# Kernel optimization log

Measured on AMD Instinct MI355X. Metric: run time of the kernel, lower is better.

## Reference

```python
import math
import jax, jax.numpy as jnp
from jax import lax
import numpy as np


D_MODEL = 1024
BATCH = 1
SEQ = 16384
DEPTH = 1
DEC_BATCH = 16
DEC_SEQ = 32
PAST_LEN = 4096

CHUNK = 64
Q_BLOCK = 128
N_MEM = 256
EPS = 1e-6
NEG_INF = -1e30
MLA_HEADS = 8
MLA_Q_RANK = 384
MLA_KV_RANK = 256
MLA_NOPE = 64
MLA_ROPE = 32
MLA_V = 64
MLA_THETA = 10000.0
MLA_SCALE = (MLA_NOPE + MLA_ROPE) ** -0.5
DIFF_HEADS = 8
DIFF_DC = 32
DIFF_V = 2 * DIFF_DC
DIFF_ROT = DIFF_DC // 4
ROPE_THETA = 500000.0
DIFF_SCALE = DIFF_DC ** -0.5
MEM_HEADS = 4
MEM_DH = 128
MEM_SCALE = MEM_DH ** -0.5
D_FF = 4 * D_MODEL
N_BRANCH = 3
DIFF_QK_W = DIFF_HEADS * 2 * DIFF_DC
DIFF_V_W = DIFF_HEADS * DIFF_V
MEM_W = MEM_HEADS * MEM_DH
MLA_O_W = MLA_HEADS * MLA_V
IN_SIZES = (MLA_Q_RANK, MLA_KV_RANK, MLA_ROPE, DIFF_QK_W, DIFF_QK_W, DIFF_V_W, MEM_W)
IN_SPLIT_POINTS = tuple(int(v) for v in np.cumsum(IN_SIZES)[:-1])
IN_WIDTH = int(sum(IN_SIZES))


def rmsnorm(x, g):
    xf = x.astype(jnp.float32)
    y = xf * lax.rsqrt(jnp.mean(xf * xf, axis=-1, keepdims=True) + EPS)
    return (y * g.astype(jnp.float32)).astype(x.dtype)


def rope(x, pos, rot_dim, theta):
    half = rot_dim // 2
    inv = jnp.power(jnp.float32(theta), -jnp.arange(half, dtype=jnp.float32) * (2.0 / rot_dim))
    ang = pos.astype(jnp.float32)[:, None] * inv[None, :]
    shape = (1, pos.shape[0]) + (1,) * (x.ndim - 3) + (half,)
    c = jnp.cos(ang).reshape(shape)
    s = jnp.sin(ang).reshape(shape)
    xf = x.astype(jnp.float32)
    x1 = xf[..., :half]
    x2 = xf[..., half:rot_dim]
    out = jnp.concatenate([x1 * c - x2 * s, x2 * c + x1 * s, xf[..., rot_dim:]], axis=-1)
    return out.astype(x.dtype)


def sweep_queries(fn, q_args, q_pos):
    t = q_pos.shape[0]
    if t <= Q_BLOCK or t % Q_BLOCK != 0:
        return fn(q_args, q_pos)
    nb = t // Q_BLOCK

    def to_blocks(a):
        return jnp.moveaxis(a.reshape((a.shape[0], nb, Q_BLOCK) + a.shape[2:]), 1, 0)

    def from_blocks(o):
        return jnp.moveaxis(o, 0, 1).reshape((o.shape[1], t) + o.shape[3:])

    blocks = jax.tree_util.tree_map(to_blocks, q_args)
    outs = lax.map(lambda bp: fn(bp[0], bp[1]), (blocks, q_pos.reshape(nb, Q_BLOCK)))
    return jax.tree_util.tree_map(from_blocks, outs)


def memory_kv(mem, norm_g, w_k, w_v):
    b, m, _ = mem.shape
    mn = rmsnorm(mem, norm_g)
    k = jnp.einsum('bmd,de->bme', mn, w_k).reshape(b, m, MEM_HEADS, MEM_DH)
    v = jnp.einsum('bmd,de->bme', mn, w_v).reshape(b, m, MEM_HEADS, MEM_DH)
    return k, v


def layer_forward(x, pos, past, mem_k, mem_v, p, lam_init):
    b, t, _ = x.shape
    f32 = jnp.float32
    xn = rmsnorm(x, p['pre_mix_g'])
    proj = jnp.einsum('btd,de->bte', xn, p['w_in'])
    cq, ckv, kr, dq, dk, dv, mq = jnp.split(proj, IN_SPLIT_POINTS, axis=-1)

    q = jnp.einsum('btr,re->bte', rmsnorm(cq, p['mla_q_norm_g']), p['mla_w_uq'])
    q = q.reshape(b, t, MLA_HEADS, MLA_NOPE + MLA_ROPE)
    q_nope = q[..., :MLA_NOPE]
    q_rope = rope(q[..., MLA_NOPE:], pos, MLA_ROPE, MLA_THETA)
    ckv_new = rmsnorm(ckv, p['mla_kv_norm_g'])
    kr_new = rope(kr[:, :, None, :], pos, MLA_ROPE, MLA_THETA)[:, :, 0, :]

    dq = rope(dq.reshape(b, t, DIFF_HEADS, 2, DIFF_DC), pos, DIFF_ROT, ROPE_THETA)
    dk_new = rope(dk.reshape(b, t, DIFF_HEADS, 2, DIFF_DC), pos, DIFF_ROT, ROPE_THETA)
    dk_new = dk_new.reshape(b, t, DIFF_HEADS, DIFF_V)
    dv_new = dv.reshape(b, t, DIFF_HEADS, DIFF_V)

    mq = mq.reshape(b, t, MEM_HEADS, MEM_DH)

    if past is None:
        ckv_all, kr_all, dk_all, dv_all = ckv_new, kr_new, dk_new, dv_new
    else:
        ckv_all = jnp.concatenate([past[0], ckv_new], axis=1)
        kr_all = jnp.concatenate([past[1], kr_new], axis=1)
        dk_all = jnp.concatenate([past[2], dk_new], axis=1)
        dv_all = jnp.concatenate([past[3], dv_new], axis=1)
    s_len = ckv_all.shape[1]
    k_chunk = jnp.arange(s_len, dtype=jnp.int32) // CHUNK
    k_nope = jnp.einsum('bsr,rhn->bshn', ckv_all, p['mla_w_uk'])
    v_mla = jnp.einsum('bsr,rhv->bshv', ckv_all, p['mla_w_uv'])
    dk_all = dk_all.reshape(b, s_len, DIFF_HEADS, 2, DIFF_DC)
    lam = (jnp.exp(jnp.sum(p['diff_lq1'].astype(f32) * p['diff_lk1'].astype(f32)))
           - jnp.exp(jnp.sum(p['diff_lq2'].astype(f32) * p['diff_lk2'].astype(f32)))
           + lam_init)

    def block(qa, q_pos):
        qn, qr, qd, qm = qa
        mask = k_chunk[None, :] <= (q_pos // CHUNK)[:, None]
        s = (jnp.einsum('bthn,bshn->bhts', qn, k_nope)
             + jnp.einsum('bthe,bse->bhts', qr, kr_all)).astype(f32) * MLA_SCALE
        pm = jax.nn.softmax(jnp.where(mask, s, NEG_INF), axis=-1).astype(v_mla.dtype)
        o_a = jnp.einsum('bhts,bshv->bthv', pm, v_mla)
        sd = jnp.einsum('bthcd,bshcd->bchts', qd, dk_all).astype(f32) * DIFF_SCALE
        pd = jax.nn.softmax(jnp.where(mask, sd, NEG_INF), axis=-1)
        a = (pd[:, 0] - lam * pd[:, 1]).astype(dv_all.dtype)
        o_b = jnp.einsum('bhts,bshv->bthv', a, dv_all)
        sm = jnp.einsum('bthd,bmhd->bhtm', qm, mem_k).astype(f32) * MEM_SCALE
        pmem = jax.nn.softmax(sm, axis=-1).astype(mem_v.dtype)
        o_c = jnp.einsum('bhtm,bmhd->bthd', pmem, mem_v)
        return (o_a, o_b, o_c)

    o_a, o_b, o_c = sweep_queries(block, (q_nope, q_rope, dq, mq), pos)
    o_mla = o_a.reshape(b, t, MLA_O_W)
    o_diff = (rmsnorm(o_b, p['diff_subln_g']) * (1.0 - lam_init)).reshape(b, t, DIFF_V_W)
    o_mem = o_c.reshape(b, t, MEM_W)

    gates = jax.nn.sigmoid(jnp.einsum('btd,de->bte', xn, p['w_gate']) + p['b_gate'])
    gates = gates.reshape(b, t, N_BRANCH, D_MODEL)
    merged = (gates[:, :, 0] * jnp.einsum('bte,ed->btd', o_mla, p['w_o_mla'])
              + gates[:, :, 1] * jnp.einsum('bte,ed->btd', o_diff, p['w_o_diff'])
              + gates[:, :, 2] * jnp.einsum('bte,ed->btd', o_mem, p['w_o_mem']))
    mix = jnp.einsum('btd,de->bte', merged, p['w_out'])
    x = x + rmsnorm(mix, p['post_mix_g'])

    h = rmsnorm(x, p['pre_mlp_g'])
    u = jax.nn.relu(jnp.einsum('btd,df->btf', h, p['w_mlp_up']))
    f = jnp.einsum('btf,fd->btd', u * u, p['w_mlp_down'])
    x = x + rmsnorm(f, p['post_mlp_g'])
    return x, (ckv_new, kr_new, dk_new, dv_new)


def setup_inputs(seed: int = 0) -> dict:
    key = jax.random.key(seed)
    keys = list(jax.random.split(key, 40))

    def nrm(shape, scale=1.0):
        return scale * jax.random.normal(keys.pop(), shape, dtype=jnp.float32)

    def gain(n):
        return 1.0 + 0.05 * nrm((DEPTH, n))

    d = D_MODEL
    return {
        'x_prompt': nrm((BATCH, SEQ, d)),
        'x_sample': nrm((DEC_BATCH, DEC_SEQ, d)),
        'cache_mla_ckv': nrm((DEPTH, DEC_BATCH, PAST_LEN, MLA_KV_RANK)),
        'cache_mla_krope': nrm((DEPTH, DEC_BATCH, PAST_LEN, MLA_ROPE)),
        'cache_diff_k': nrm((DEPTH, DEC_BATCH, PAST_LEN, DIFF_HEADS, DIFF_V)),
        'cache_diff_v': nrm((DEPTH, DEC_BATCH, PAST_LEN, DIFF_HEADS, DIFF_V)),
        'cache_mem_k': nrm((DEPTH, DEC_BATCH, N_MEM, MEM_HEADS, MEM_DH)),
        'cache_mem_v': nrm((DEPTH, DEC_BATCH, N_MEM, MEM_HEADS, MEM_DH)),
        'mem_prompt': nrm((BATCH, N_MEM, d)),
        'pre_mix_g': gain(d),
        'w_in': nrm((DEPTH, d, IN_WIDTH), d ** -0.5),
        'mla_q_norm_g': gain(MLA_Q_RANK),
        'mla_w_uq': nrm((DEPTH, MLA_Q_RANK, MLA_HEADS * (MLA_NOPE + MLA_ROPE)), MLA_Q_RANK ** -0.5),
        'mla_kv_norm_g': gain(MLA_KV_RANK),
        'mla_w_uk': nrm((DEPTH, MLA_KV_RANK, MLA_HEADS, MLA_NOPE), MLA_KV_RANK ** -0.5),
        'mla_w_uv': nrm((DEPTH, MLA_KV_RANK, MLA_HEADS, MLA_V), MLA_KV_RANK ** -0.5),
        'diff_lq1': nrm((DEPTH, DIFF_DC), 0.1),
        'diff_lk1': nrm((DEPTH, DIFF_DC), 0.1),
        'diff_lq2': nrm((DEPTH, DIFF_DC), 0.1),
        'diff_lk2': nrm((DEPTH, DIFF_DC), 0.1),
        'diff_subln_g': gain(DIFF_V),
        'mem_norm_g': gain(d),
        'w_mem_k': nrm((DEPTH, d, MEM_W), d ** -0.5),
        'w_mem_v': nrm((DEPTH, d, MEM_W), d ** -0.5),
        'w_o_mla': nrm((DEPTH, MLA_O_W, d), MLA_O_W ** -0.5),
        'w_o_diff': nrm((DEPTH, DIFF_V_W, d), DIFF_V_W ** -0.5),
        'w_o_mem': nrm((DEPTH, MEM_W, d), MEM_W ** -0.5),
        'w_gate': nrm((DEPTH, d, N_BRANCH * d), d ** -0.5),
        'b_gate': nrm((DEPTH, N_BRANCH * d), 0.01),
        'w_out': nrm((DEPTH, d, d), d ** -0.5),
        'post_mix_g': gain(d),
        'pre_mlp_g': gain(d),
        'w_mlp_up': nrm((DEPTH, d, D_FF), d ** -0.5),
        'w_mlp_down': nrm((DEPTH, D_FF, d), D_FF ** -0.5),
        'post_mlp_g': gain(d),
    }


def reference(x_prompt, x_sample, cache_mla_ckv, cache_mla_krope, cache_diff_k, cache_diff_v,
              cache_mem_k, cache_mem_v, mem_prompt, pre_mix_g, w_in, mla_q_norm_g, mla_w_uq,
              mla_kv_norm_g, mla_w_uk, mla_w_uv, diff_lq1, diff_lk1, diff_lq2, diff_lk2,
              diff_subln_g, mem_norm_g, w_mem_k, w_mem_v, w_o_mla, w_o_diff, w_o_mem, w_gate,
              b_gate, w_out, post_mix_g, pre_mlp_g, w_mlp_up, w_mlp_down, post_mlp_g):
    past_len = cache_mla_ckv.shape[2]
    pos_p = jnp.arange(x_prompt.shape[1], dtype=jnp.int32)
    pos_s = past_len + jnp.arange(x_sample.shape[1], dtype=jnp.int32)
    xp, xs = x_prompt, x_sample
    p_ckv, p_kr, p_dk, p_dv, p_mk, p_mv = [], [], [], [], [], []
    s_ckv, s_kr, s_dk, s_dv = [], [], [], []
    for l in range(DEPTH):
        lam_init = 0.8 - 0.6 * math.exp(-0.3 * l)
        p = {
            'pre_mix_g': pre_mix_g[l], 'w_in': w_in[l],
            'mla_q_norm_g': mla_q_norm_g[l], 'mla_w_uq': mla_w_uq[l],
            'mla_kv_norm_g': mla_kv_norm_g[l], 'mla_w_uk': mla_w_uk[l], 'mla_w_uv': mla_w_uv[l],
            'diff_lq1': diff_lq1[l], 'diff_lk1': diff_lk1[l],
            'diff_lq2': diff_lq2[l], 'diff_lk2': diff_lk2[l], 'diff_subln_g': diff_subln_g[l],
            'w_o_mla': w_o_mla[l], 'w_o_diff': w_o_diff[l], 'w_o_mem': w_o_mem[l],
            'w_gate': w_gate[l], 'b_gate': b_gate[l], 'w_out': w_out[l],
            'post_mix_g': post_mix_g[l], 'pre_mlp_g': pre_mlp_g[l],
# ... rest of the reference not shown
```

## Files before the change

### kernel.hip

```cpp
#include <hip/hip_runtime.h>
#include <hip/hip_cooperative_groups.h>
#include <cstdio>
#include <cstdint>
namespace cg = cooperative_groups;
namespace pg8 {
#define PG8_LAS __attribute__((address_space(3)))
typedef unsigned short bf16_t;
typedef short bf16x8 __attribute__((ext_vector_type(8)));
typedef float f32x4 __attribute__((ext_vector_type(4)));
typedef unsigned u32x4 __attribute__((ext_vector_type(4)));
constexpr int BM = 256, BK = 64, HALF = 128, HTB = HALF * BK * 2  , STAGE_BYTES = 8 * HTB, NXCD = 8, WGM = 8;

__host__ __device__ __forceinline__ int lds_byte(int r, int c) { const int st = (r >> 4) * 2 + (c >> 5), rr = r & 15, cc = c & 31, ob = rr * 64 + cc * 2; return st * 1024 + (ob ^ (((ob >> 9) & 1) << 5)); }
__host__ __device__ __forceinline__ void stage_rc(int b, int& R, int& C) { const int st = b / 1024, sb = b % 1024, swz = sb ^ (((sb >> 9) & 1) << 5); R = (st >> 1) * 16 + swz / 64; C = (st & 1) * 32 + (swz % 64) / 2; }
__host__ __device__ __forceinline__ int perm32(int rho) { const int n = rho >> 4, i = rho & 15; return 8 * (i >> 2) + 4 * n + (i & 3); }

struct Unit { int pm, pn, kofs; };
struct Gemm { const bf16_t* A; const bf16_t* Bt; int M, N, K, KL; };

struct StaticOrder {
    int nM, nN, nwg, G, c;
    __host__ __device__ void init(int M, int N, int G_, int c_) { nM = M / BM; nN = N / BM; nwg = nM * nN; G = G_; c = c_; }
    __host__ __device__ bool next(int i, Unit& u) const {
        const long L = (long)i * G + c; if (L >= nwg) return false;
// ... 468 lines not shown
};
struct EpiPart {
    static constexpr bool PERM = true, AFTER_DRAIN = false, MID = false;
    float* P; int KSH;
    DI void operator()(const f32x4 (&acc)[2][2][4][2], const pg8::Unit& u, int wr, int wc, int fr, int fq) const {
        const int row0 = (u.pm - 64) * 256 + wr * 64 + fr; float* base = P + (size_t)(u.kofs >> KSH) * (512 * 1024);
#pragma unroll
        for (int bj = 0; bj < 2; ++bj) {
            const int c = u.pn * 256 + bj * 128 + wc * 32 + 8 * fq;
            EPI_ROWS_BEGIN
                float* p = base + (size_t)row * 1024 + c; *(f32x4*)p = v0; *(f32x4*)(p + 4) = v1;
            EPI_ROWS_END
        }
    }
};

struct Chunk { u32x4 a, b; };
template <bool F32> DI void ld_chunk(Chunk& c, const void* base, size_t eoff, bool valid) {
    c.a = (u32x4){0u, 0u, 0u, 0u}; c.b = (u32x4){0u, 0u, 0u, 0u};
    if (valid) {
        if (F32) { const __attribute__((address_space(1))) float* p = (const __attribute__((address_space(1))) float*)base + eoff; c.a = *(const __attribute__((address_space(1))) u32x4*)p; c.b = *(const __attribute__((address_space(1))) u32x4*)(p + 4); }
        else { c.a = *(const __attribute__((address_space(1))) u32x4*)((const __attribute__((address_space(1))) bf16*)base + eoff); }
    }
}
#define GASP __attribute__((address_space(1)))
template <bool F32> DI void ld_chunk2(Chunk& c, const GASP unsigned char* p, bool valid) {
    c.a = (u32x4){0u, 0u, 0u, 0u}; c.b = (u32x4){0u, 0u, 0u, 0u};
    if (valid) { c.a = *(const GASP u32x4*)p; if (F32) c.b = *(const GASP u32x4*)(p + 16); }
}
template <bool F32> DI u32x4 cvt_chunk(const Chunk& c) {
    if (!F32) return c.a;
    u32x4 w;
    w.x = pk2(__uint_as_float(c.a.x), __uint_as_float(c.a.y)); w.y = pk2(__uint_as_float(c.a.z), __uint_as_float(c.a.w));
    w.z = pk2(__uint_as_float(c.b.x), __uint_as_float(c.b.y)); w.w = pk2(__uint_as_float(c.b.z), __uint_as_float(c.b.w));
    return w;
}
typedef short v4i16_t __attribute__((ext_vector_type(4)));
DI s16x4 vtr(const LAS unsigned char* p) { return __builtin_bit_cast(s16x4, __builtin_amdgcn_ds_read_tr16_b64_v4i16((LAS v4i16_t*)p)); }
DI bf16x8 pack8(const f32x16& s, int b) {
    u32x4 w; w.x = pk2(s[b], s[b + 1]); w.y = pk2(s[b + 2], s[b + 3]); w.z = pk2(s[b + 4], s[b + 5]); w.w = pk2(s[b + 6], s[b + 7]);
    return __builtin_bit_cast(bf16x8, w);
}

struct AU {
    const bf16* Q; int ldq; int qrow0; int nq;
    const void* Ka; const void* Kb; int ldk; int nsplit;
    const bf16* Kr; int ldkr;
    const void* Va; const void* Vb; int ldv;
    int nkeys; int limbase;
    bf16* O; int ldo;
    float lam; const float* subg;
};

template <int MODE, bool F32>
DI void attn_unit(LAS unsigned char* lds, const AU& a, const int tid_in) {
    int tid = tid_in; asm volatile("" : "+v"(tid));
    constexpr int NS = (MODE == 1) ? 2 : 1;
    constexpr int DQK = (MODE == 0) ? 96 : (MODE == 1 ? 64 : 128);
    constexpr int DV = (MODE == 2) ? 128 : 64;
    constexpr int NKS = DQK / 16, NDB = DV / 32;
    constexpr int KSTR = DQK * 2 + 16, VSTR = DV * 2 + 16, KBY = 64 * KSTR, VBY = 64 * VSTR;
    constexpr int KC = (MODE == 0) ? 64 : DQK, KCH = KC / 8, NKJ = KC / 64, VCH = DV / 8, NVJ = DV / 64;
    constexpr bool PREF = (MODE != 2);
    constexpr int NDH = 1;
    constexpr bool PVA = (MODE != 1);
    constexpr float THR = 8.f;
    const int lane = tid & 63, wave = __builtin_amdgcn_readfirstlane(tid >> 6), r = lane & 31, h = lane >> 5;
    const int NT = (a.nkeys + 63) >> 6;
    int lim = a.limbase + (wave >> 1); if (lim > NT - 1) lim = NT - 1;
    const bool active = wave * 32 < a.nq;
    const int ntw = active ? lim + 1 : 0;
#ifndef AT_STAGGER
#define AT_STAGGER 0
#endif
    const bool late = AT_STAGGER && wave >= 4;
    bf16x8 qf[NKS];
#pragma unroll
    for (int s = 0; s < NKS; ++s) {
        qf[s] = (bf16x8){0, 0, 0, 0, 0, 0, 0, 0};
        if (active) qf[s] = *(const bf16x8*)(a.Q + (size_t)(a.qrow0 + wave * 32 + r) * a.ldq + 16 * s + 8 * h);
    }
    float mrun[NS], lrun[NS]; f32x16 o[NS][NDB]; f32x16 sA, sB; f32x16 negm[NS]; bf16x8 pf[NS][2][2];
#pragma unroll
    for (int c = 0; c < NS; ++c) { mrun[c] = 0.f; lrun[c] = 0.f;
#pragma unroll
        for (int i = 0; i < 16; ++i) { sA[i] = 0.f; sB[i] = 0.f; negm[c][i] = 0.f; }
#pragma unroll
        for (int x = 0; x < 4; ++x) pf[c][x >> 1][x & 1] = (bf16x8){0, 0, 0, 0, 0, 0, 0, 0};
#pragma unroll
        for (int d = 0; d < NDB; ++d)
#pragma unroll
            for (int i = 0; i < 16; ++i) o[c][d][i] = 0.f; }
    Chunk ck[NKJ], cr, cv[NVJ];
    constexpr int ESZ = F32 ? 4 : 2;
    int koff_[NKJ], krw_[NKJ], voff_[NVJ], vrw_[NVJ];
#pragma unroll
    for (int j = 0; j < NKJ; ++j) { const int q_ = tid + 512 * j; krw_[j] = q_ / KCH; koff_[j] = (krw_[j] * 512 + (q_ % KCH) * 8) * ESZ; }
#pragma unroll
    for (int j = 0; j < NVJ; ++j) { const int q_ = tid + 512 * j; vrw_[j] = q_ / VCH; voff_[j] = (vrw_[j] * 512 + (q_ % VCH) * 8) * ESZ; }
    cr.a = (u32x4){0u, 0u, 0u, 0u}; cr.b = cr.a;
    const int qq = (lane & 15) >> 2, pp = lane & 3, blk = (lane >> 4) & 1;
    const int kroff = r * KSTR + h * 16, vroff = (4 * h + qq) * VSTR + (16 * blk + 4 * pp) * 2;
#define AT_LOAD(t) do { const int kv0_ = (t) * 64; const bool fs_ = kv0_ < a.nsplit; const size_t tb_ = (size_t)(fs_ ? kv0_ : kv0_ - a.nsplit) * 512; \
        const GASP unsigned char* kbs_ = (const GASP unsigned char*)(fs_ ? a.Ka : a.Kb) + tb_ * ESZ; const GASP unsigned char* vbs_ = (const GASP unsigned char*)(fs_ ? a.Va : a.Vb) + tb_ * ESZ; \
        _Pragma("unroll") for (int j = 0; j < NKJ; ++j) ld_chunk2<F32>(ck[j], kbs_ + koff_[j], kv0_ + krw_[j] < a.nkeys); \
        if (MODE == 0) { if (tid < 256) ld_chunk2<false>(cr, (const GASP unsigned char*)a.Kr + (size_t)kv0_ * 64 + (size_t)((tid >> 2) * 64 + (tid & 3) * 16), kv0_ + (tid >> 2) < a.nkeys); } \
        _Pragma("unroll") for (int j = 0; j < NVJ; ++j) ld_chunk2<F32>(cv[j], vbs_ + voff_[j], kv0_ + vrw_[j] < a.nkeys); } while (0)
#define AT_COMMIT(t) do { LAS unsigned char* kb_ = lds + ((t) % 3) * KBY; LAS unsigned char* vb_ = lds + 3 * KBY + ((t) & 3) * VBY; \
        _Pragma("unroll") for (int j = 0; j < NKJ; ++j) { const int q_ = tid + 512 * j, rw_ = q_ / KCH, ch_ = q_ % KCH; *(LAS u32x4*)(kb_ + rw_ * KSTR + ch_ * 16) = cvt_chunk<F32>(ck[j]); } \
        if (MODE == 0) { if (tid < 256) { const int rw_ = tid >> 2, ch_ = tid & 3; *(LAS u32x4*)(kb_ + rw_ * KSTR + 128 + ch_ * 16) = cr.a; } } \
        _Pragma("unroll") for (int j = 0; j < NVJ; ++j) { const int q_ = tid + 512 * j, rw_ = q_ / VCH, ch_ = q_ % VCH; *(LAS u32x4*)(vb_ + rw_ * VSTR + ch_ * 16) = cvt_chunk<F32>(cv[j]); } } while (0)
#define AT_QKC(tt, c) do { const LAS unsigned char* kp_ = lds + (((tt) % 3) * KBY + kroff); const bool halft_ = (a.nkeys - (tt) * 64) <= 32; \
        f32x16 s0_ = negm[c], s1_ = negm[c];     \
        constexpr int KSN_ = (MODE == 1) ? 2 : NKS; constexpr int KBT_ = (KSN_ > 4) ? ((KSN_ % 4 == 0) ? 4 : 3) : KSN_; \
        _Pragma("unroll") for (int kb0 = 0; kb0 < KSN_; kb0 += KBT_) { \
            bf16x8 kf_[2 * KBT_]; \
            _Pragma("unroll") for (int ks = 0; ks < KBT_; ++ks) { const int kk = ((MODE == 1) ? 2 * (c) : 0) + kb0 + ks; \
                kf_[2 * ks] = *(const LAS bf16x8*)(kp_ + kk * 32); kf_[2 * ks + 1] = *(const LAS bf16x8*)(kp_ + 32 * KSTR + kk * 32); } \
            __builtin_amdgcn_sched_barrier(0); \
            _Pragma("unroll") for (int ks = 0; ks < KBT_; ++ks) { const int kk = ((MODE == 1) ? 2 * (c) : 0) + kb0 + ks; \
                s0_ = __builtin_amdgcn_mfma_f32_32x32x16_bf16(kf_[2 * ks], qf[kk], s0_, 0, 0, 0); \
                s1_ = __builtin_amdgcn_mfma_f32_32x32x16_bf16(kf_[2 * ks + 1], qf[kk], s1_, 0, 0, 0); } \
            __builtin_amdgcn_sched_barrier(0); } \
        if (halft_) { _Pragma("unroll") for (int i = 0; i < 16; ++i) s1_[i] = -1e30f; } \
        sA = s0_; sB = s1_; } while (0)
#define AT_SM(tt, c) do { \
        float mx = fmaxf(sA[0], sB[0]); \
        _Pragma("unroll") for (int i = 1; i < 16; ++i) mx = fmaxf(fmaxf(sA[i], sB[i]), mx); \
        mx = fmaxf(mx, __shfl_xor(mx, 32)); \
        if ((tt) == 0) {     \
            mrun[c] = mx; \
            _Pragma("unroll") for (int i = 0; i < 16; ++i) { sA[i] -= mx; sB[i] -= mx; negm[c][i] = -mx; } \
        } else if (__any(mx > THR)) {     \
            const float dl = fmaxf(mx, 0.f); const float al = __builtin_amdgcn_exp2f(-dl); mrun[c] += dl; lrun[c] *= al; \
            _Pragma("unroll") for (int d = 0; d < NDB; ++d) _Pragma("unroll") for (int i = 0; i < 16; ++i) o[c][d][i] *= al; \
            const float nm = -mrun[c]; \
            _Pragma("unroll") for (int i = 0; i < 16; ++i) { sA[i] -= dl; sB[i] -= dl; negm[c][i] = nm; } } \
        float ps = 0.f; \
        _Pragma("unroll") for (int i = 0; i < 16; ++i) { sA[i] = __builtin_amdgcn_exp2f(sA[i]); sB[i] = __builtin_amdgcn_exp2f(sB[i]); ps += sA[i] + sB[i]; } \
        lrun[c] += ps; \
        pf[c][0][0] = pack8(sA, 0); pf[c][0][1] = pack8(sA, 8); pf[c][1][0] = pack8(sB, 0); pf[c][1][1] = pack8(sB, 8); } while (0)
#define AT_VRD(tt, d0) do { const LAS unsigned char* vp0_ = lds + (3 * KBY + ((tt) & 3) * VBY + vroff); \
        _Pragma("unroll") for (int dd = 0; dd < NDH; ++dd) _Pragma("unroll") for (int kb = 0; kb < 2; ++kb) _Pragma("unroll") for (int sp = 0; sp < 2; ++sp) { \
            const LAS unsigned char* vp = vp0_ + ((kb * 32 + sp * 16) * VSTR + ((d0) + dd) * 64); \
            vlo_[dd * 4 + kb * 2 + sp] = vtr(vp); vhi_[dd * 4 + kb * 2 + sp] = vtr(vp + 8 * VSTR); } } while (0)
#define AT_PVM(d0) do { _Pragma("unroll") for (int dd = 0; dd < NDH; ++dd) _Pragma("unroll") for (int kb = 0; kb < 2; ++kb) _Pragma("unroll") for (int sp = 0; sp < 2; ++sp) { \
            const s16x4 lo = vlo_[dd * 4 + kb * 2 + sp], hi = vhi_[dd * 4 + kb * 2 + sp]; \
            const bf16x8 vf = (bf16x8){lo[0], lo[1], lo[2], lo[3], hi[0], hi[1], hi[2], hi[3]}; \
            _Pragma("unroll") for (int c = 0; c < NS; ++c) o[c][(d0) + dd] = __builtin_amdgcn_mfma_f32_32x32x16_bf16(vf, pf[c][kb][sp], o[c][(d0) + dd], 0, 0, 0); } } while (0)
#define AT_PHA(tt) do { AT_QKC(tt, 0); if (MODE == 1) { AT_SM(tt, 0); } } while (0)
#define AT_PHB(tt) do { s16x4 vlo_[NDH * 4], vhi_[NDH * 4]; \
        AT_VRD(tt, 0); \
        __builtin_amdgcn_sched_barrier(0); \
        if (MODE == 1) { AT_QKC(tt, 1); AT_SM(tt, NS - 1); } else { AT_SM(tt, 0); } \
        __builtin_amdgcn_sched_barrier(0); \
        AT_PVM(0); \
        _Pragma("unroll") for (int d0 = NDH; d0 < NDB; d0 += NDH) { __builtin_amdgcn_sched_barrier(0); AT_VRD(tt, d0); __builtin_amdgcn_sched_barrier(0); AT_PVM(d0); } } while (0)
#define AT_BAR() asm volatile("s_waitcnt lgkmcnt(0)\n\ts_barrier" ::: "memory")
    AT_LOAD(0); AT_COMMIT(0);
    if (NT > 1) { AT_LOAD(1); AT_COMMIT(1); }
    AT_BAR();
    if (late) AT_BAR();
    for (int t = 0; t < NT; ++t) {
        if (PREF && t + 2 < NT) AT_LOAD(t + 2);
        if (PVA) {
// ... 121 lines not shown
    unsigned sum, cnt, mine, sp = 0u;
    for (;;) {
        sum = 0u; cnt = 0u; mine = 0u;
#pragma unroll
        for (unsigned j = 0; j < 16; ++j) { const unsigned c = xb_ld(&bar[XB_XCNT(j)]); sum += c; cnt += (c > 0u) ? 1u : 0u; mine = (j == x) ? c : mine; }
        if (sum == G) break;
        __builtin_amdgcn_s_sleep(1);
        if ((++sp & 255u) == 0u) { if (xb_ld(&bar[XB_TMO])) break; if (sp > XB_SPIN_CAP) { atomicAdd(&bar[XB_TMO], 1u); break; } }
    }
    nloc = mine > 0u ? mine : 1u; nx = cnt > 0u ? cnt : 1u;
}

__device__ __forceinline__ void xcd_barrier(const XcdBarrier& b) {
    asm volatile("s_waitcnt vmcnt(0)" ::: "memory");
    __syncthreads();
    if (threadIdx.x == 0) {
        unsigned* bar = b.bar;
        __builtin_amdgcn_s_waitcnt(0);
        unsigned nloc = b.st[0], nx = b.st[1];
        if (nloc == 0u) { xcd_barrier_complete(bar, b.x, nloc, nx); b.st[0] = nloc; b.st[1] = nx; }
        const unsigned old = xb_add(&bar[XB_XSUB(b.x)], 1u);
        const unsigned gen = old / nloc;
        if (old + 1u == (gen + 1u) * nloc) {
            __builtin_amdgcn_fence(__ATOMIC_RELEASE, "agent");
            asm volatile("s_waitcnt vmcnt(0)" ::: "memory");
            const unsigned og = xb_add(&bar[XB_TOP], 1u);
            const unsigned tg = og / nx;
            if (og + 1u == (tg + 1u) * nx) xb_add(&bar[XB_TOPGEN], 1u);
            else XB_SPIN(xb_ld(&bar[XB_TOPGEN]) == tg, bar);
            __builtin_amdgcn_fence(__ATOMIC_ACQUIRE, "agent");
            xb_add(&bar[XB_XGEN(b.x)], 1u);
            asm volatile("s_waitcnt vmcnt(0)" ::: "memory");
        } else {
            XB_SPIN(xb_ld(&bar[XB_XGEN(b.x)]) == gen, bar);
            __builtin_amdgcn_fence(__ATOMIC_ACQUIRE, "agent");
            asm volatile("s_waitcnt vmcnt(0)" ::: "memory");
        }
    }
    __syncthreads();
}

struct Args { const float* in[35]; float* out; unsigned char* ws; int ph_lo, ph_hi; };

constexpr int NPHASE = 11;
constexpr int LDS_BYTES = 147456;

__global__ void __launch_bounds__(512, 2) fwd_kernel(Args args) {
    extern __shared__ __attribute__((aligned(16))) unsigned char lds_raw[];
    LAS unsigned char* lds = (LAS unsigned char*)lds_raw;
    cg::grid_group grid = cg::this_grid();
    volatile LAS unsigned* MISC = (volatile LAS unsigned*)(lds + 131072 + 320);
    if (threadIdx.x < 64) MISC[threadIdx.x] = 0u;
    __syncthreads();
    XcdBarrier xbar; xbar.bar = (unsigned*)args.ws; xbar.x = 0; xbar.st = MISC + 8;
    const int G = gridDim.x, bid = blockIdx.x;
    const int NGW = G * 8;
#define PHASE_IDS int tid = threadIdx.x; asm volatile("" : "+v"(tid)); const int lane = tid & 63, wave = __builtin_amdgcn_readfirstlane(tid >> 6); const int gw = bid * 8 + wave; (void)lane; (void)gw;
    unsigned char* ws = args.ws; float* out = args.out;
    const int lo = args.ph_lo, hi = args.ph_hi;
#ifndef PHM
#define PHM 0x7ff
#endif
#define IN(k) (((PHM >> (k)) & 1) && lo <= (k) && (k) < hi)
#ifndef REPM
#define REPM 0
#endif
#define REPS(k) for (int rq_ = 0; rq_ < (((REPM >> (k)) & 1) ? 2 : 1); ++rq_)
#define SEAM(k) do { if (IN(k) && IN((k) + 1)) { if ((k) == 0) { grid.sync(); xbar = xcd_barrier_post((unsigned*)args.ws, MISC + 8); } else xcd_barrier(xbar); } } while (0)
#define XN ((bf16*)(ws + WS_XN))
#define GB ((bf16*)(ws + WS_G))
#define CQ ((bf16*)(ws + WS_CQ))
#define CQN ((bf16*)(ws + WS_CQN))
#define QM ((bf16*)(ws + WS_QM))
#define DQ ((bf16*)(ws + WS_DQ))
#define MQ ((bf16*)(ws + WS_MQ))
#define DKP ((bf16*)(ws + WS_DKP))
#define DVP ((bf16*)(ws + WS_DVP))
#define KR ((bf16*)(ws + WS_KR))
#define MKB ((bf16*)(ws + WS_MK))
#define MVB ((bf16*)(ws + WS_MV))
#define LAT ((bf16*)(ws + WS_LAT))
#define KN ((bf16*)(ws + WS_KN))
#define VM ((bf16*)(ws + WS_VM))
#define OA ((bf16*)(ws + WS_OA))
#define MRG ((float*)(ws + WS_MRG))
#define MRGB ((bf16*)(ws + WS_MRGB))
#define MIX ((float*)(ws + WS_MIX))
#define UB ((bf16*)(ws + WS_U))
#define TABM ((float*)(ws + WS_TABM))
#define TABD ((float*)(ws + WS_TABD))

    if (IN(0)) REPS(0) {
        PHASE_IDS
        LAS float* scr = (LAS float*)(lds + wave * 16384);
        {
            constexpr int I_IN = 16 * 85, I_G = 16 * 96, I_UQ = 6 * 24, I_UK = 4 * 16, I_MK = 16 * 16, I_O = 8 * 32, I_OUT = 16 * 32, I_UP = 16 * 128, I_DN = 64 * 32;
            constexpr int NITEMS = I_IN + I_G + I_UQ + 2 * I_UK + 2 * I_MK + 3 * I_O + I_OUT + I_UP + I_DN;
            for (int it = gw; it < NITEMS; it += NGW) {
                int r = it;
                if (r < I_IN) { p0_transpose_item(INP(10), 1024, 2720, (bf16*)(ws + W_ING), 0, scr, r, lane); continue; } r -= I_IN;
                if (r < I_G) { p0_transpose_item(INP(27), 1024, 3072, (bf16*)(ws + W_ING), INWP, scr, r, lane); continue; } r -= I_G;
                if (r < I_UQ) { p0_transpose_item(INP(12), 384, 768, (bf16*)(ws + W_UQ), 0, scr, r, lane); continue; } r -= I_UQ;
                if (r < I_UK) { p0_transpose_item(INP(14), 256, 512, (bf16*)(ws + W_UKV), 0, scr, r, lane); continue; } r -= I_UK;
                if (r < I_UK) { p0_transpose_item(INP(15), 256, 512, (bf16*)(ws + W_UKV), 512, scr, r, lane); continue; } r -= I_UK;
                if (r < I_MK) { p0_transpose_item(INP(22), 1024, 512, (bf16*)(ws + W_MEM), 0, scr, r, lane); continue; } r -= I_MK;
                if (r < I_MK) { p0_transpose_item(INP(23), 1024, 512, (bf16*)(ws + W_MEM), 512, scr, r, lane); continue; } r -= I_MK;
                if (r < I_O) { p0_transpose_item(INP(24), 512, 1024, (bf16*)(ws + W_OM), 0, scr, r, lane, 1536, 0); continue; } r -= I_O;
                if (r < I_O) { p0_transpose_item(INP(25), 512, 1024, (bf16*)(ws + W_OM), 0, scr, r, lane, 1536, 512); continue; } r -= I_O;
                if (r < I_O) { p0_transpose_item(INP(26), 512, 1024, (bf16*)(ws + W_OM), 0, scr, r, lane, 1536, 1024); continue; } r -= I_O;
                if (r < I_OUT) { p0_transpose_item(INP(29), 1024, 1024, (bf16*)(ws + W_OUT), 0, scr, r, lane); continue; } r -= I_OUT;
                if (r < I_UP) { p0_transpose_item(INP(32), 1024, 4096, (bf16*)(ws + W_UP), 0, scr, r, lane); continue; } r -= I_UP;
                p0_transpose_item(INP(33), 4096, 1024, (bf16*)(ws + W_DN), 0, scr, r, lane);
            }
        }
        if (bid == 0) for (int i = tid; i < XCD_BAR_WORDS; i += 512) __hip_atomic_store((unsigned*)ws + i, 0u, RLX_AGENT);
        for (int i = gw * 64 + lane; i < 96 * 1024 / 8; i += NGW * 64) *(u32x4*)((bf16*)(ws + W_ING) + (size_t)2720 * 1024 + (size_t)i * 8) = (u32x4){0u, 0u, 0u, 0u};
        for (int m = gw; m < MROWS + NMEM; m += NGW) {
            if (m < SEQ) rms_row_1024(INP(0) + (size_t)m * DM, INP(9), XN + (size_t)m * DM, lane);
            else if (m < MROWS) rms_row_1024(INP(1) + (size_t)(m - SEQ) * DM, INP(9), XN + (size_t)m * DM, lane);
            else rms_row_1024(INP(8) + (size_t)(m - MROWS) * DM, INP(21), MRGB + (size_t)(m - MROWS) * DM, lane);
        }
        for (int i = gw; i < NSB * PAST; i += NGW) {
            const int b = i >> 12, s = i & 4095;
            const f32x4 v = *((const f32x4*)(INP(2) + (size_t)i * 256) + lane);
            u32x2 w; w.x = pk2(v.x, v.y); w.y = pk2(v.z, v.w);
            *((u32x2*)(LAT + (size_t)(SEQ + b * SKEYS + s) * 256) + lane) = w;
        }
        for (int i = gw; i < NSB * PAST / 8; i += NGW) {
            const int rowi = i * 8 + (lane >> 3); const int b = rowi >> 12, s = rowi & 4095;
            const f32x4 v = *((const f32x4*)(INP(3) + (size_t)rowi * 32) + (lane & 7));
            u32x2 w; w.x = pk2(v.x, v.y); w.y = pk2(v.z, v.w);
            *((u32x2*)(KR + (size_t)(SEQ + b * SKEYS + s) * 32) + (lane & 7)) = w;
        }
        for (int i = gw * 64 + lane; i < NSB * NMEM * 512 / 4; i += NGW * 64) {
            const f32x4 a = *((const f32x4*)INP(6) + i), b = *((const f32x4*)INP(7) + i);
            u32x2 w; w.x = pk2(a.x, a.y); w.y = pk2(a.z, a.w); *((u32x2*)(MKB + (size_t)NMEM * 512) + i) = w;
            w.x = pk2(b.x, b.y); w.y = pk2(b.z, b.w); *((u32x2*)(MVB + (size_t)NMEM * 512) + i) = w;
        }
        for (int i = gw * 64 + lane; i < SEQ * 16; i += NGW * 64) {
            const int pos = i >> 4, f = i & 15;
            const float inv = powf(10000.0f, -(float)f * (2.0f / 32.0f)); const float ang = (float)pos * inv;
            TABM[(size_t)pos * 32 + f] = cosf(ang); TABM[(size_t)pos * 32 + 16 + f] = sinf(ang);
        }
        for (int i = gw * 64 + lane; i < SEQ * 4; i += NGW * 64) {
            const int pos = i >> 2, f = i & 3;
            const float inv = powf(500000.0f, -(float)f * (2.0f / 8.0f)); const float ang = (float)pos * inv;
            TABD[(size_t)pos * 8 + f] = cosf(ang); TABD[(size_t)pos * 8 + 4 + f] = sinf(ang);
        }
        asm volatile("s_waitcnt vmcnt(0) lgkmcnt(0)" ::: "memory");
        __syncthreads();
    }
    SEAM(0);

    if (IN(1)) REPS(1) {
        {
            pg8::Gemm g{MRGB, (const bf16*)(ws + W_MEM), NMEM, 1024, 1024}; pg8::StaticOrder S; S.init(NMEM, 1024, G, (bid + 4) % G);
            EpiMemKV E{out, MKB, MVB};
            pg8::gemm_phase<EpiMemKV, pg8::StaticOrder, true, true>(lds, g, S, E);
        }
        {
            pg8::Gemm g{XN, (const bf16*)(ws + W_ING), MROWS, NING, 1024}; pg8::StaticOrder S; S.init(MROWS, NING, G, bid);
            EpiP1 E{CQ, KR, DQ, DKP, DVP, MQ, GB, out, INP(28), TABM, TABD};
            pg8::gemm_phase<EpiP1, pg8::StaticOrder, true, true>(lds, g, S, E);
        }
    }
    SEAM(1);

    if (IN(2)) {
        PHASE_IDS
        for (int row = gw; row < MROWS; row += NGW) {
            {
                u32x4 raw = (u32x4){0u, 0u, 0u, 0u};
                if (lane < 48) raw = *((const u32x4*)(CQ + (size_t)row * 384) + lane);
                float v[8] = {bf_lo(raw.x), bf_hi(raw.x), bf_lo(raw.y), bf_hi(raw.y), bf_lo(raw.z), bf_hi(raw.z), bf_lo(raw.w), bf_hi(raw.w)};
                float s = 0.f;
#pragma unroll
                for (int e = 0; e < 8; ++e) s += v[e] * v[e];
                const float rstd = rsqrtf(wave_sum(s) * (1.f / 384.f) + EPSN);
                if (lane < 48) {
                    const f32x4 g0 = *((const f32x4*)INP(11) + 2 * lane), g1 = *((const f32x4*)INP(11) + 2 * lane + 1);
                    u32x4 w; w.x = pk2(v[0] * rstd * g0.x, v[1] * rstd * g0.y); w.y = pk2(v[2] * rstd * g0.z, v[3] * rstd * g0.w);
                    w.z = pk2(v[4] * rstd * g1.x, v[5] * rstd * g1.y); w.w = pk2(v[6] * rstd * g1.z, v[7] * rstd * g1.w);
                    *((u32x4*)(CQN + (size_t)row * 384) + lane) = w;
                }
            }
            {
                float* p = out_row(out, row, O_PCKV, O_SCKV, 256);
                f32x4 v = *((const f32x4*)p + lane);
                const float s = (v.x * v.x + v.y * v.y) + (v.z * v.z + v.w * v.w);
                const float rstd = rsqrtf(wave_sum(s) * (1.f / 256.f) + EPSN);
                const f32x4 gg = *((const f32x4*)INP(13) + lane);
                v.x *= rstd * gg.x; v.y *= rstd * gg.y; v.z *= rstd * gg.z; v.w *= rstd * gg.w;
                *((f32x4*)p + lane) = v;
                u32x2 w; w.x = pk2(v.x, v.y); w.y = pk2(v.z, v.w);
                *((u32x2*)(LAT + (size_t)row_krow(row) * 256) + lane) = w;
            }
        }
    }
    SEAM(2);

    if (IN(3)) REPS(3) {
#ifndef NO_P3A
        {
            pg8::Gemm g{CQN, (const bf16*)(ws + W_UQ), MROWS, 768, 384}; pg8::StaticOrder S; S.init(MROWS, 768, G, bid);
            EpiUQ E{QM, TABM};
            pg8::gemm_phase<EpiUQ, pg8::StaticOrder, true, true>(lds, g, S, E);
        }
#endif
#ifndef NO_P3B
        {
            pg8::Gemm g{LAT, (const bf16*)(ws + W_UKV), MKROWS, 1024, 256}; pg8::StaticOrder S; S.init(MKROWS, 1024, G, bid);
            EpiBf16Split E{KN, VM};
            pg8::gemm_phase<EpiBf16Split, pg8::StaticOrder, true, true>(lds, g, S, E);
        }
#endif
    }
    SEAM(3);

#ifndef REP_P4
#define REP_P4 1
#endif
    if (IN(4)) for (int rep_ = 0; rep_ < REP_P4; ++rep_) {
        PHASE_IDS
        float lam;
        {
            float sa = 0.f, sb = 0.f;
            if (lane < 32) { sa = INP(16)[lane] * INP(17)[lane]; sb = INP(18)[lane] * INP(19)[lane]; }
            sa = wave_sum(sa); sb = wave_sum(sb);
            lam = expf(sa) - expf(sb) + LAM_INIT;
        }
        constexpr int BIG = 1 << 30;
#define O_MLA OA
#define O_DIFF (OA + 512)
#define O_MEM (OA + 1024)
#ifndef KMASK
#define KMASK 15
#endif
#define AU_INIT(a) AU a; a.lam = lam; a.subg = INP(20); a.ldo = 512; a.Kb = nullptr; a.Vb = nullptr; a.Kr = KR; a.ldkr = 32; a.nsplit = BIG; a.ldk = 512; a.ldv = 512; a.limbase = BIG / 2;
#ifndef REP_MLA
#define REP_MLA 1
#endif
        if (KMASK & 1) for (int rp_ = 0; rp_ < REP_MLA; ++rp_) for (int it = bid; it < (rp_ == 0 ? 384 : 256); it += G) {
            const int ne = it < 256 ? 2 : 1;
#pragma unroll 1
            for (int e = 0; e < ne; ++e) {
                AU_INIT(a)
                if (it < 256) { const int head = it & 7, pair = it >> 3, qb = e == 0 ? 63 - pair : pair;
                    a.qrow0 = qb * 256; a.nq = 256; a.nkeys = (qb + 1) * 256; a.limbase = 4 * qb;
                    a.Q = QM + head * 96; a.ldq = 768; a.Ka = KN + head * 64; a.Va = VM + head * 64; a.O = O_MLA + head * 64;
                } else { const int jj = it - 256, b = jj >> 3, head = jj & 7; const size_t k0 = (size_t)SEQ + (size_t)b * SKEYS;
                    a.qrow0 = SEQ + b * 32; a.nq = 32; a.nkeys = SKEYS;
                    a.Q = QM + head * 96; a.ldq = 768; a.Ka = KN + k0 * 512 + head * 64; a.Kr = KR + k0 * 32; a.Va = VM + k0 * 512 + head * 64; a.O = O_MLA + head * 64; }
                attn_unit<0, false>(lds, a, tid);
            }
        }
#ifndef REP_DIFF
#define REP_DIFF 1
#endif
        if (KMASK & 2) for (int rp_ = 0; rp_ < REP_DIFF; ++rp_) for (int it = bid; it < 256; it += G) {
#pragma unroll 1
            for (int e = 0; e < 2; ++e) {
                AU_INIT(a)
                const int head = it & 7, pair = it >> 3, qb = e == 0 ? 63 - pair : pair;
                a.qrow0 = qb * 256; a.nq = 256; a.nkeys = (qb + 1) * 256; a.limbase = 4 * qb;
                a.Q = DQ + head * 64; a.ldq = 512; a.Ka = DKP + head * 64; a.Va = DVP + head * 64; a.O = O_DIFF + head * 64;
                attn_unit<1, false>(lds, a, tid);
            }
        }
        if (KMASK & 4) for (int it = (bid + G / 2) % G; it < 128; it += G) {
            AU_INIT(a)
            const int b = it >> 3, head = it & 7;
            a.qrow0 = SEQ + b * 32; a.nq = 32; a.nkeys = SKEYS; a.Q = DQ + head * 64; a.ldq = 512; a.nsplit = PAST;
            a.Ka = INP(4) + (size_t)b * PAST * 512 + head * 64; a.Kb = out + O_SDK + (size_t)b * 32 * 512 + head * 64;
            a.Va = INP(5) + (size_t)b * PAST * 512 + head * 64; a.Vb = out + O_SDV + (size_t)b * 32 * 512 + head * 64;
            a.O = O_DIFF + head * 64;
            attn_unit<1, true>(lds, a, tid);
        }
        if (KMASK & 8) for (int it = bid; it < 320; it += G) {
            AU_INIT(a)
            a.nkeys = NMEM; a.ldq = 512;
            if (it < 256) { const int qb = it >> 2, hm = it & 3; a.qrow0 = qb * 256; a.nq = 256; a.Q = MQ + hm * 128; a.Ka = MKB + hm * 128; a.Va = MVB + hm * 128; a.O = O_MEM + hm * 128; }
            else { const int jj = it - 256, b = jj >> 2, hm = jj & 3; a.qrow0 = SEQ + b * 32; a.nq = 32; a.Q = MQ + hm * 128;
                a.Ka = MKB + (size_t)(1 + b) * NMEM * 512 + hm * 128; a.Va = MVB + (size_t)(1 + b) * NMEM * 512 + hm * 128; a.O = O_MEM + hm * 128; }
            attn_unit<2, false>(lds, a, tid);
        }
#undef AU_INIT
    }
    SEAM(4);

    if (IN(5)) REPS(5) {
        pg8::Gemm g{OA, (const bf16*)(ws + W_OM), MROWS, 1024, 1536, 0}; pg8::StaticOrder S; S.init(MROWS, 1024, G, bid); EpiMergeK E{GB, MRGB};
        pg8::gemm_phase<EpiMergeK, pg8::StaticOrder, true, true>(lds, g, S, E);
    }
    SEAM(5);

    if (IN(6)) REPS(6) {
        { pg8::Gemm g{MRGB, (const bf16*)(ws + W_OUT), SEQ, 1024, 1024, 0}; pg8::StaticOrder S; S.init(SEQ, 1024, G, bid); EpiF32 E{MIX, 1024};
          pg8::gemm_phase<EpiF32, pg8::StaticOrder, true, true>(lds, g, S, E); }
        { int kl = 128; asm volatile("" : "+s"(kl));
          pg8::Gemm g{MRGB, (const bf16*)(ws + W_OUT), MROWS, 1024, 1024, kl}; PieceOrder S{8, kl, G, (bid + 96) % G}; EpiPart E{(float*)(ws + WS_PART), 7};
          pg8::gemm_phase<EpiPart, PieceOrder, true, true>(lds, g, S, E); }
    }
    SEAM(6);

    if (IN(7)) REPS(7) {
        PHASE_IDS
        for (int row = gw; row < MROWS; row += NGW) {
            const float* xr = row < SEQ ? INP(0) + (size_t)row * DM : INP(1) + (size_t)(row - SEQ) * DM;
            const f32x4* mr = (const f32x4*)(MIX + (size_t)row * DM) + lane;
            f32x4 v[4]; float s = 0.f;
#pragma unroll
            for (int j = 0; j < 4; ++j) {
                if (row < SEQ) v[j] = mr[64 * j];
                else { const f32x4* pr = (const f32x4*)((const float*)(ws + WS_PART) + (size_t)(row - SEQ) * DM) + lane + 64 * j; v[j] = pr[0];
#pragma unroll
                    for (int sl = 1; sl < 8; ++sl) v[j] += pr[(size_t)sl * (512 * 1024 / 4)]; }
                s += (v[j].x * v[j].x + v[j].y * v[j].y) + (v[j].z * v[j].z + v[j].w * v[j].w); }
            const float rstd = rsqrtf(wave_sum(s) * (1.f / 1024.f) + EPSN);
            float s2 = 0.f;
#pragma unroll
            for (int j = 0; j < 4; ++j) { const f32x4 gg = *((const f32x4*)INP(30) + lane + 64 * j); const f32x4 xx = *((const f32x4*)xr + lane + 64 * j);
                v[j].x = xx.x + v[j].x * rstd * gg.x; v[j].y = xx.y + v[j].y * rstd * gg.y; v[j].z = xx.z + v[j].z * rstd * gg.z; v[j].w = xx.w + v[j].w * rstd * gg.w;
                s2 += (v[j].x * v[j].x + v[j].y * v[j].y) + (v[j].z * v[j].z + v[j].w * v[j].w);
                *((f32x4*)(out + O_Y + (size_t)row * DM) + lane + 64 * j) = v[j]; }
            const float rstd2 = rsqrtf(wave_sum(s2) * (1.f / 1024.f) + EPSN);
#pragma unroll
            for (int j = 0; j < 4; ++j) { const f32x4 gg = *((const f32x4*)INP(31) + lane + 64 * j);
                u32x2 w; w.x = pk2(v[j].x * rstd2 * gg.x, v[j].y * rstd2 * gg.y); w.y = pk2(v[j].z * rstd2 * gg.z, v[j].w * rstd2 * gg.w);
                *((u32x2*)(XN + (size_t)row * DM) + lane + 64 * j) = w; }
        }
    }
    SEAM(7);

    if (IN(8)) REPS(8) {
        pg8::Gemm g{XN, (const bf16*)(ws + W_UP), MROWS, DFF, 1024}; pg8::StaticOrder S; S.init(MROWS, DFF, G, bid); EpiUp E{UB};
        pg8::gemm_phase<EpiUp, pg8::StaticOrder, true, true>(lds, g, S, E);
    }
    SEAM(8);

    if (IN(9)) REPS(9) {
        { pg8::Gemm g{UB, (const bf16*)(ws + W_DN), SEQ, 1024, DFF, 0}; pg8::StaticOrder S; S.init(SEQ, 1024, G, bid); EpiF32 E{MIX, 1024};
          pg8::gemm_phase<EpiF32, pg8::StaticOrder, true, true>(lds, g, S, E); }
        { pg8::Gemm g{UB, (const bf16*)(ws + W_DN), MROWS, 1024, DFF, 256}; PieceOrder S{16, 256, G, bid}; EpiPart E{(float*)(ws + WS_PART), 8};
          pg8::gemm_phase<EpiPart, PieceOrder, true, true>(lds, g, S, E); }
    }
    SEAM(9);

    if (IN(10)) {
        PHASE_IDS
        for (int row = gw; row < MROWS; row += NGW) {
            const f32x4* fr_ = (const f32x4*)(MIX + (size_t)row * DM) + lane;
            f32x4 v[4]; float s = 0.f;
#pragma unroll
            for (int j = 0; j < 4; ++j) {
                if (row < SEQ) v[j] = fr_[64 * j];
                else { const f32x4* pr = (const f32x4*)((const float*)(ws + WS_PART) + (size_t)(row - SEQ) * DM) + lane + 64 * j; v[j] = pr[0];
#pragma unroll
                    for (int sl = 1; sl < 16; ++sl) v[j] += pr[(size_t)sl * (512 * 1024 / 4)]; }
                s += (v[j].x * v[j].x + v[j].y * v[j].y) + (v[j].z * v[j].z + v[j].w * v[j].w); }
            const float rstd = rsqrtf(wave_sum(s) * (1.f / 1024.f) + EPSN);
#pragma unroll
            for (int j = 0; j < 4; ++j) { const f32x4 gg = *((const f32x4*)INP(34) + lane + 64 * j); f32x4* yp = (f32x4*)(out + O_Y + (size_t)row * DM) + lane + 64 * j; const f32x4 xx = *yp;
                f32x4 y; y.x = xx.x + v[j].x * rstd * gg.x; y.y = xx.y + v[j].y * rstd * gg.y; y.z = xx.z + v[j].z * rstd * gg.z; y.w = xx.w + v[j].w * rstd * gg.w; *yp = y; }
        }
    }
#undef IN
#undef SEAM
}

#ifndef MK_N_LAUNCHES
#define MK_N_LAUNCHES 1
#endif

extern "C" void kernel_launch(void* const* d_in, const int* in_sizes, int n_in, void* d_out, int out_size, void* d_ws, size_t ws_size, hipStream_t stream) {
    static int grid = 0;
    if (grid == 0) {
        if (n_in != 35 || out_size != (int)O_END || ws_size < WS_END) { fprintf(stderr, "kernel_launch: unexpected shapes: n_in %d out %d ws %zu\n", n_in, out_size, ws_size); grid = -1; return; }
        int dev = 0, cus = 0, per_cu = 0;
        hipGetDevice(&dev); hipDeviceGetAttribute(&cus, hipDeviceAttributeMultiprocessorCount, dev);
        if (hipFuncSetAttribute((const void*)fwd_kernel, hipFuncAttributeMaxDynamicSharedMemorySize, LDS_BYTES) != hipSuccess) { fprintf(stderr, "kernel_launch: hipFuncSetAttribute failed\n"); grid = -1; return; }
        hipOccupancyMaxActiveBlocksPerMultiprocessor(&per_cu, (const void*)fwd_kernel, 512, LDS_BYTES);
        (void)hipGetLastError();
        if (per_cu < 1) per_cu = 1;
        grid = cus;
    }
    if (grid < 0) return;
    Args a{};
    for (int i = 0; i < 35; ++i) a.in[i] = (const float*)d_in[i];
    a.out = (float*)d_out; a.ws = (unsigned char*)d_ws;
#if MK_N_LAUNCHES == 1
    a.ph_lo = 0; a.ph_hi = NPHASE;
    void* kargs[] = {&a};
    hipError_t e = hipLaunchCooperativeKernel((const void*)fwd_kernel, dim3(grid), dim3(512), kargs, LDS_BYTES, stream);
    if (e != hipSuccess) fprintf(stderr, "cooperative launch failed: %s (grid %d)\n", hipGetErrorString(e), grid);
#else
    for (int p = 0; p < NPHASE; ++p) { a.ph_lo = p; a.ph_hi = p + 1; hipLaunchKernelGGL(fwd_kernel, dim3(grid), dim3(512), LDS_BYTES, stream, a); }
#endif
}
```

Before: 2.211 ms.

## Specialize full-tile attention, replace first grid sync with XCD barrier, host-reset barrier words

Adds a FULL template flag to the attention unit so prompt-side tiles, whose key counts are multiples of 64, skip the split-source select, per-row bounds checks and the half-tile masking. The combined MLA loop is split into separate prompt and sample loops. The barrier words are now zeroed by a host memset before launch instead of by block 0 inside phase 0, which lets the first seam use the XCD barrier rather than a full grid.sync. One GEMM's tile order is rotated by a block offset. In exchange, each launch adds an extra memset, and the FULL path assumes key counts that exactly fill every tile.

```diff
diff --git a/kernel.hip b/kernel.hip
--- a/kernel.hip
+++ b/kernel.hip
@@ -544,7 +544,7 @@
     float lam; const float* subg;
 };
 
-template <int MODE, bool F32>
+template <int MODE, bool F32, bool FULL>
 DI void attn_unit(LAS unsigned char* lds, const AU& a, const int tid_in) {
     int tid = tid_in; asm volatile("" : "+v"(tid));
     constexpr int NS = (MODE == 1) ? 2 : 1;
@@ -593,16 +593,16 @@
     cr.a = (u32x4){0u, 0u, 0u, 0u}; cr.b = cr.a;
     const int qq = (lane & 15) >> 2, pp = lane & 3, blk = (lane >> 4) & 1;
     const int kroff = r * KSTR + h * 16, vroff = (4 * h + qq) * VSTR + (16 * blk + 4 * pp) * 2;
-#define AT_LOAD(t) do { const int kv0_ = (t) * 64; const bool fs_ = kv0_ < a.nsplit; const size_t tb_ = (size_t)(fs_ ? kv0_ : kv0_ - a.nsplit) * 512; \
+#define AT_LOAD(t) do { const int kv0_ = (t) * 64; const bool fs_ = FULL || kv0_ < a.nsplit; const size_t tb_ = (size_t)(fs_ ? kv0_ : kv0_ - a.nsplit) * 512; \
         const GASP unsigned char* kbs_ = (const GASP unsigned char*)(fs_ ? a.Ka : a.Kb) + tb_ * ESZ; const GASP unsigned char* vbs_ = (const GASP unsigned char*)(fs_ ? a.Va : a.Vb) + tb_ * ESZ; \
-        _Pragma("unroll") for (int j = 0; j < NKJ; ++j) ld_chunk2<F32>(ck[j], kbs_ + koff_[j], kv0_ + krw_[j] < a.nkeys); \
-        if (MODE == 0) { if (tid < 256) ld_chunk2<false>(cr, (const GASP unsigned char*)a.Kr + (size_t)kv0_ * 64 + (size_t)((tid >> 2) * 64 + (tid & 3) * 16), kv0_ + (tid >> 2) < a.nkeys); } \
-        _Pragma("unroll") for (int j = 0; j < NVJ; ++j) ld_chunk2<F32>(cv[j], vbs_ + voff_[j], kv0_ + vrw_[j] < a.nkeys); } while (0)
+        _Pragma("unroll") for (int j = 0; j < NKJ; ++j) ld_chunk2<F32>(ck[j], kbs_ + koff_[j], FULL || kv0_ + krw_[j] < a.nkeys); \
+        if (MODE == 0) { if (tid < 256) ld_chunk2<false>(cr, (const GASP unsigned char*)a.Kr + (size_t)kv0_ * 64 + (size_t)((tid >> 2) * 64 + (tid & 3) * 16), FULL || kv0_ + (tid >> 2) < a.nkeys); } \
+        _Pragma("unroll") for (int j = 0; j < NVJ; ++j) ld_chunk2<F32>(cv[j], vbs_ + voff_[j], FULL || kv0_ + vrw_[j] < a.nkeys); } while (0)
 #define AT_COMMIT(t) do { LAS unsigned char* kb_ = lds + ((t) % 3) * KBY; LAS unsigned char* vb_ = lds + 3 * KBY + ((t) & 3) * VBY; \
         _Pragma("unroll") for (int j = 0; j < NKJ; ++j) { const int q_ = tid + 512 * j, rw_ = q_ / KCH, ch_ = q_ % KCH; *(LAS u32x4*)(kb_ + rw_ * KSTR + ch_ * 16) = cvt_chunk<F32>(ck[j]); } \
         if (MODE == 0) { if (tid < 256) { const int rw_ = tid >> 2, ch_ = tid & 3; *(LAS u32x4*)(kb_ + rw_ * KSTR + 128 + ch_ * 16) = cr.a; } } \
         _Pragma("unroll") for (int j = 0; j < NVJ; ++j) { const int q_ = tid + 512 * j, rw_ = q_ / VCH, ch_ = q_ % VCH; *(LAS u32x4*)(vb_ + rw_ * VSTR + ch_ * 16) = cvt_chunk<F32>(cv[j]); } } while (0)
-#define AT_QKC(tt, c) do { const LAS unsigned char* kp_ = lds + (((tt) % 3) * KBY + kroff); const bool halft_ = (a.nkeys - (tt) * 64) <= 32; \
+#define AT_QKC(tt, c) do { const LAS unsigned char* kp_ = lds + (((tt) % 3) * KBY + kroff); const bool halft_ = !FULL && (a.nkeys - (tt) * 64) <= 32; \
         f32x16 s0_ = negm[c], s1_ = negm[c];     \
         constexpr int KSN_ = (MODE == 1) ? 2 : NKS; constexpr int KBT_ = (KSN_ > 4) ? ((KSN_ % 4 == 0) ? 4 : 3) : KSN_; \
         _Pragma("unroll") for (int kb0 = 0; kb0 < KSN_; kb0 += KBT_) { \
@@ -830,7 +830,7 @@
     volatile LAS unsigned* MISC = (volatile LAS unsigned*)(lds + 131072 + 320);
     if (threadIdx.x < 64) MISC[threadIdx.x] = 0u;
     __syncthreads();
-    XcdBarrier xbar; xbar.bar = (unsigned*)args.ws; xbar.x = 0; xbar.st = MISC + 8;
+    XcdBarrier xbar = xcd_barrier_post((unsigned*)args.ws, MISC + 8);
     const int G = gridDim.x, bid = blockIdx.x;
     const int NGW = G * 8;
 #define PHASE_IDS int tid = threadIdx.x; asm volatile("" : "+v"(tid)); const int lane = tid & 63, wave = __builtin_amdgcn_readfirstlane(tid >> 6); const int gw = bid * 8 + wave; (void)lane; (void)gw;
@@ -844,7 +844,7 @@
 #define REPM 0
 #endif
 #define REPS(k) for (int rq_ = 0; rq_ < (((REPM >> (k)) & 1) ? 2 : 1); ++rq_)
-#define SEAM(k) do { if (IN(k) && IN((k) + 1)) { if ((k) == 0) { grid.sync(); xbar = xcd_barrier_post((unsigned*)args.ws, MISC + 8); } else xcd_barrier(xbar); } } while (0)
+#define SEAM(k) do { if (IN(k) && IN((k) + 1)) { if (lo < 0) grid.sync(); xcd_barrier(xbar); } } while (0)
 #define XN ((bf16*)(ws + WS_XN))
 #define GB ((bf16*)(ws + WS_G))
 #define CQ ((bf16*)(ws + WS_CQ))
@@ -891,7 +891,6 @@
                 p0_transpose_item(INP(33), 4096, 1024, (bf16*)(ws + W_DN), 0, scr, r, lane);
             }
         }
-        if (bid == 0) for (int i = tid; i < XCD_BAR_WORDS; i += 512) __hip_atomic_store((unsigned*)ws + i, 0u, RLX_AGENT);
         for (int i = gw * 64 + lane; i < 96 * 1024 / 8; i += NGW * 64) *(u32x4*)((bf16*)(ws + W_ING) + (size_t)2720 * 1024 + (size_t)i * 8) = (u32x4){0u, 0u, 0u, 0u};
         for (int m = gw; m < MROWS + NMEM; m += NGW) {
             if (m < SEQ) rms_row_1024(INP(0) + (size_t)m * DM, INP(9), XN + (size_t)m * DM, lane);
@@ -987,7 +986,7 @@
 #endif
 #ifndef NO_P3B
         {
-            pg8::Gemm g{LAT, (const bf16*)(ws + W_UKV), MKROWS, 1024, 256}; pg8::StaticOrder S; S.init(MKROWS, 1024, G, bid);
+            pg8::Gemm g{LAT, (const bf16*)(ws + W_UKV), MKROWS, 1024, 256}; pg8::StaticOrder S; S.init(MKROWS, 1024, G, (bid + 58) % G);
             EpiBf16Split E{KN, VM};
             pg8::gemm_phase<EpiBf16Split, pg8::StaticOrder, true, true>(lds, g, S, E);
         }
@@ -1015,22 +1014,22 @@
 #define KMASK 15
 #endif
 #define AU_INIT(a) AU a; a.lam = lam; a.subg = INP(20); a.ldo = 512; a.Kb = nullptr; a.Vb = nullptr; a.Kr = KR; a.ldkr = 32; a.nsplit = BIG; a.ldk = 512; a.ldv = 512; a.limbase = BIG / 2;
-#ifndef REP_MLA
-#define REP_MLA 1
-#endif
-        if (KMASK & 1) for (int rp_ = 0; rp_ < REP_MLA; ++rp_) for (int it = bid; it < (rp_ == 0 ? 384 : 256); it += G) {
-            const int ne = it < 256 ? 2 : 1;
+        if (KMASK & 1) for (int it = bid; it < 256; it += G) {
 #pragma unroll 1
-            for (int e = 0; e < ne; ++e) {
+            for (int e = 0; e < 2; ++e) {
                 AU_INIT(a)
-                if (it < 256) { const int head = it & 7, pair = it >> 3, qb = e == 0 ? 63 - pair : pair;
-                    a.qrow0 = qb * 256; a.nq = 256; a.nkeys = (qb + 1) * 256; a.limbase = 4 * qb;
-                    a.Q = QM + head * 96; a.ldq = 768; a.Ka = KN + head * 64; a.Va = VM + head * 64; a.O = O_MLA + head * 64;
-                } else { const int jj = it - 256, b = jj >> 3, head = jj & 7; const size_t k0 = (size_t)SEQ + (size_t)b * SKEYS;
-                    a.qrow0 = SEQ + b * 32; a.nq = 32; a.nkeys = SKEYS;
-                    a.Q = QM + head * 96; a.ldq = 768; a.Ka = KN + k0 * 512 + head * 64; a.Kr = KR + k0 * 32; a.Va = VM + k0 * 512 + head * 64; a.O = O_MLA + head * 64; }
-                attn_unit<0, false>(lds, a, tid);
+                const int head = it & 7, pair = it >> 3, qb = e == 0 ? 63 - pair : pair;
+                a.qrow0 = qb * 256; a.nq = 256; a.nkeys = (qb + 1) * 256; a.limbase = 4 * qb;
+                a.Q = QM + head * 96; a.ldq = 768; a.Ka = KN + head * 64; a.Va = VM + head * 64; a.O = O_MLA + head * 64;
+                attn_unit<0, false, true>(lds, a, tid);
             }
+        }
+        if (KMASK & 1) for (int it = bid; it < 128; it += G) {
+            AU_INIT(a)
+            const int b = it >> 3, head = it & 7; const size_t k0 = (size_t)SEQ + (size_t)b * SKEYS;
+            a.qrow0 = SEQ + b * 32; a.nq = 32; a.nkeys = SKEYS;
+            a.Q = QM + head * 96; a.ldq = 768; a.Ka = KN + k0 * 512 + head * 64; a.Kr = KR + k0 * 32; a.Va = VM + k0 * 512 + head * 64; a.O = O_MLA + head * 64;
+            attn_unit<0, false, false>(lds, a, tid);
         }
 #ifndef REP_DIFF
 #define REP_DIFF 1
@@ -1042,7 +1041,7 @@
                 const int head = it & 7, pair = it >> 3, qb = e == 0 ? 63 - pair : pair;
                 a.qrow0 = qb * 256; a.nq = 256; a.nkeys = (qb + 1) * 256; a.limbase = 4 * qb;
                 a.Q = DQ + head * 64; a.ldq = 512; a.Ka = DKP + head * 64; a.Va = DVP + head * 64; a.O = O_DIFF + head * 64;
-                attn_unit<1, false>(lds, a, tid);
+                attn_unit<1, false, true>(lds, a, tid);
             }
         }
         if (KMASK & 4) for (int it = (bid + G / 2) % G; it < 128; it += G) {
@@ -1052,7 +1051,7 @@
             a.Ka = INP(4) + (size_t)b * PAST * 512 + head * 64; a.Kb = out + O_SDK + (size_t)b * 32 * 512 + head * 64;
             a.Va = INP(5) + (size_t)b * PAST * 512 + head * 64; a.Vb = out + O_SDV + (size_t)b * 32 * 512 + head * 64;
             a.O = O_DIFF + head * 64;
-            attn_unit<1, true>(lds, a, tid);
+            attn_unit<1, true, false>(lds, a, tid);
         }
         if (KMASK & 8) for (int it = bid; it < 320; it += G) {
             AU_INIT(a)
@@ -1060,7 +1059,7 @@
             if (it < 256) { const int qb = it >> 2, hm = it & 3; a.qrow0 = qb * 256; a.nq = 256; a.Q = MQ + hm * 128; a.Ka = MKB + hm * 128; a.Va = MVB + hm * 128; a.O = O_MEM + hm * 128; }
             else { const int jj = it - 256, b = jj >> 2, hm = jj & 3; a.qrow0 = SEQ + b * 32; a.nq = 32; a.Q = MQ + hm * 128;
                 a.Ka = MKB + (size_t)(1 + b) * NMEM * 512 + hm * 128; a.Va = MVB + (size_t)(1 + b) * NMEM * 512 + hm * 128; a.O = O_MEM + hm * 128; }
-            attn_unit<2, false>(lds, a, tid);
+            attn_unit<2, false, true>(lds, a, tid);
         }
 #undef AU_INIT
     }
@@ -1163,6 +1162,7 @@
         grid = cus;
     }
     if (grid < 0) return;
+    if (hipMemsetAsync(d_ws, 0, 16384, stream) != hipSuccess) { fprintf(stderr, "kernel_launch: memset of the barrier words failed\n"); return; }
     Args a{};
     for (int i = 0; i < 35; ++i) a.in[i] = (const float*)d_in[i];
     a.out = (float*)d_out; a.ws = (unsigned char*)d_ws;
```

Measured after the change: 2.123 ms. 1.04x faster.
